# Kernel optimization log

Hardware: AMD Instinct MI355X
Metric: run time of the kernel (lower is better)

The kernel has to match this reference:

```python
import math, functools
import jax, jax.numpy as jnp
from jax import lax
import numpy as np


D_MODEL = 1024
BATCH = 8
SEQ = 4096
DEPTH = 2

GRID_W = 64
CTX_LEN = 256
EPS = 1e-6
ROPE_BASE = 10000.0
N_MOD = 6
F32 = jnp.float32
RET_HEADS = 4
RET_DK = 64
RET_DV = 128
RET_QK = RET_HEADS * RET_DK
RET_WIDTH = RET_HEADS * RET_DV
RET_CHUNK = 128
S5_WIDTH = D_MODEL - RET_WIDTH
S5_GROUP = 16
S5_GROUPS = S5_WIDTH // S5_GROUP
S5_STATE = 64
AB_CUTS = (RET_QK, 2 * RET_QK, 2 * RET_QK + RET_WIDTH, 2 * RET_QK + RET_WIDTH + S5_WIDTH)
AB_IN = 2 * RET_QK + 2 * RET_WIDTH + S5_WIDTH
HG_HEADS = 8
HG_DK = D_MODEL // HG_HEADS
HG_DV = D_MODEL // HG_HEADS
HG_CHUNK = 32
D_FF = 4 * D_MODEL
N_EVEN = (DEPTH + 1) // 2
N_ODD = DEPTH // 2


def _rmsnorm(x, g):
    xf = x.astype(F32)
    y = xf * lax.rsqrt(jnp.mean(jnp.square(xf), axis=-1, keepdims=True) + EPS)
    return (y * g.astype(F32)).astype(x.dtype)


def _head_rms(o):
    return o * lax.rsqrt(jnp.mean(jnp.square(o), axis=-1, keepdims=True) + EPS)


def _modulate(h, shift, scale):
    return h * (1.0 + scale) + shift


def _adaln(cond, w, b, n):
    return jnp.split(jax.nn.silu(cond) @ w + b, n, axis=-1)


def _sqrelu_mlp(h, w1, w2):
    return jnp.square(jax.nn.relu(h @ w1)) @ w2


def _flip(t, rev):
    return t[:, ::-1] if rev else t


def _split_heads(t, d):
    return t.astype(F32).reshape(t.shape[0], t.shape[1], -1, d)


def _grid_rope(n_tok):
    rows = n_tok // GRID_W
    row = jnp.broadcast_to(jnp.arange(rows, dtype=F32)[:, None], (rows, GRID_W)).reshape(-1)
    col = jnp.broadcast_to(jnp.arange(GRID_W, dtype=F32)[None, :], (rows, GRID_W)).reshape(-1)
    n_freq = RET_DK // 4
    inv = ROPE_BASE ** (-jnp.arange(n_freq, dtype=F32) / n_freq)
    ang = jnp.concatenate([row[:, None] * inv, col[:, None] * inv], axis=-1)
    return jnp.cos(ang), jnp.sin(ang)


def _rope(t, cos, sin):
    half = t.shape[-1] // 2
    t1, t2 = t[..., :half], t[..., half:]
    cs, sn = cos[None, :, None, :], sin[None, :, None, :]
    return jnp.concatenate([t1 * cs - t2 * sn, t1 * sn + t2 * cs], axis=-1)


def _retention_chunks(q, k, v, log_gamma, s0):
    b, n, h, _ = q.shape
    dv = v.shape[-1]
    c = min(RET_CHUNK, n)
    nc = n // c
    rs = lambda t: jnp.moveaxis(t.reshape(b, nc, c, h, t.shape[-1]), 1, 0)
    qc, kc, vc = rs(q), rs(k), rs(v)
    pos = jnp.arange(c, dtype=F32)
    diff = pos[:, None] - pos[None, :]
    decay = jnp.where(diff >= 0, jnp.exp(jnp.maximum(diff, 0.0)[None] * log_gamma[:, None, None]), 0.0)
    q_dec = jnp.exp((pos[:, None] + 1.0) * log_gamma[None])
    k_dec = jnp.exp((c - 1.0 - pos)[:, None] * log_gamma[None])
    c_dec = jnp.exp(c * log_gamma)
    att = jnp.einsum('nbihd,nbjhd->nbhij', qc, kc) * decay
    o_intra = jnp.einsum('nbhij,nbjhe->nbihe', att, vc)

    def step(s, inp):
        qn, kn, vn = inp
        o = jnp.einsum('bihd,ih,bhde->bihe', qn, q_dec, s)
        s = c_dec[None, :, None, None] * s + jnp.einsum('bjhd,jh,bjhe->bhde', kn, k_dec, vn)
        return s, o

    s_end, o_inter = lax.scan(step, s0, (qc, kc, vc))
    out = jnp.moveaxis(o_intra + o_inter, 0, 1).reshape(b, n, h, dv)
    return out, s_end


def _retention_state(k, v, log_gamma):
    n = k.shape[1]
    w = jnp.exp((n - 1.0 - jnp.arange(n, dtype=F32))[:, None] * log_gamma[None])
    return jnp.einsum('blhd,lh,blhe->bhde', k, w, v)


def _s5_discretise(a_re, a_im, log_dt, b_re, b_im):
    a_re, a_im = a_re.astype(F32), a_im.astype(F32)
    dt = jnp.exp(log_dt.astype(F32))[:, None]
    mag = jnp.exp(a_re * dt)
    ang = a_im * dt
    ab_re, ab_im = mag * jnp.cos(ang), mag * jnp.sin(ang)
    nr, ni = ab_re - 1.0, ab_im
    den = jnp.square(a_re) + jnp.square(a_im)
    fr = (nr * a_re + ni * a_im) / den
    fi = (ni * a_re - nr * a_im) / den
    b_re, b_im = b_re.astype(F32), b_im.astype(F32)
    bb_re = fr[..., None] * b_re - fi[..., None] * b_im
    bb_im = fr[..., None] * b_im + fi[..., None] * b_re
    return ab_re, ab_im, bb_re, bb_im


def _complex_affine_combine(e1, e2):
    a1r, a1i, b1r, b1i = e1
    a2r, a2i, b2r, b2i = e2
    return (a2r * a1r - a2i * a1i,
            a2r * a1i + a2i * a1r,
            a2r * b1r - a2i * b1i + b2r,
            a2r * b1i + a2i * b1r + b2i)


def _s5_scan(u, ab_re, ab_im, bb_re, bb_im, h0_re, h0_im):
    n = u.shape[1]
    x_re = jnp.einsum('blgm,gpm->blgp', u, bb_re)
    x_im = jnp.einsum('blgm,gpm->blgp', u, bb_im)
    x_re = x_re.at[:, 0].add(ab_re * h0_re - ab_im * h0_im)
    x_im = x_im.at[:, 0].add(ab_re * h0_im + ab_im * h0_re)
    shape = (1, n) + ab_re.shape
    a_re = jnp.broadcast_to(ab_re, shape)
    a_im = jnp.broadcast_to(ab_im, shape)
    _, _, h_re, h_im = lax.associative_scan(_complex_affine_combine, (a_re, a_im, x_re, x_im), axis=1)
    return h_re, h_im


def _s5_readout(h_re, h_im, c_re, c_im):
    return (jnp.einsum('blgp,gmp->blgm', h_re, c_re.astype(F32))
            - jnp.einsum('blgp,gmp->blgm', h_im, c_im.astype(F32)))


def _hgrn_gates(raw, lb):
    log_f = jnp.log(lb + (1.0 - lb) * jax.nn.sigmoid(raw))
    k = (1.0 - lb) * jax.nn.sigmoid(-raw)
    return log_f, k


def _hgrn_chunks(q, k, v, log_f, s0):
    b, n, h, _ = q.shape
    dv = v.shape[-1]
    c = min(HG_CHUNK, n)
    nc = n // c
    rs = lambda t: jnp.moveaxis(t.reshape(b, nc, c, h, t.shape[-1]), 1, 0)
    qc, kc, vc, lf = rs(q), rs(k), rs(v), rs(log_f)
    cum = jnp.cumsum(lf, axis=2)
    tot = cum[:, :, -1:]
    q_in = qc * jnp.exp(cum)
    k_in = kc * jnp.exp(-cum)
    k_out = kc * jnp.exp(tot - cum)
    mask = jnp.tril(jnp.ones((c, c), dtype=bool))
    att = jnp.where(mask, jnp.einsum('nbihd,nbjhd->nbhij', q_in, k_in), 0.0)
    o_intra = jnp.einsum('nbhij,nbjhe->nbihe', att, vc)

    def step(s, inp):
        qn, kn, vn, dn = inp
        o = jnp.einsum('bihd,bhde->bihe', qn, s)
        s = jnp.exp(dn)[:, 0, :, :, None] * s + jnp.einsum('bjhd,bjhe->bhde', kn, vn)
        return s, o

    s_end, o_inter = lax.scan(step, s0, (q_in, k_out, vc, tot))
    out = jnp.moveaxis(o_intra + o_inter, 0, 1).reshape(b, n, h, dv)
    return out, s_end


def _hgrn_state(k, v, log_f):
    cum = jnp.cumsum(log_f, axis=1)
    w = jnp.exp(cum[:, -1:] - cum)
    return jnp.einsum('blhd,blhe->bhde', k * w, v)


def _retention_s5_mixer(xl, xc, cos, sin, w_in, w_out, ret_logit, a_re, a_im, log_dt, b_re, b_im,
                        c_re, c_im, d_skip, w_glu, b_glu, ctx_out):
    b, n, _ = xl.shape
    bc, nc_tok, _ = xc.shape
    k_scale = RET_DK ** -0.5
    ql, kl, vl, ul, gl = jnp.split(xl @ w_in, AB_CUTS, axis=-1)
    if ctx_out:
        qc, kc, vc, uc, gc = jnp.split(xc @ w_in, AB_CUTS, axis=-1)
        qc = _split_heads(qc, RET_DK)
    else:
        kc, vc, uc = jnp.split(xc @ w_in[:, RET_QK:AB_CUTS[3]], [RET_QK, RET_QK + RET_WIDTH], axis=-1)
    ql = _rope(_split_heads(ql, RET_DK), cos, sin)
    kl = _rope(_split_heads(kl, RET_DK), cos, sin) * k_scale
    vl = _split_heads(vl, RET_DV)
    kc = _split_heads(kc, RET_DK) * k_scale
    vc = _split_heads(vc, RET_DV)
    ul_g = ul.astype(F32).reshape(b, n, S5_GROUPS, S5_GROUP)
    uc_g = uc.astype(F32).reshape(bc, nc_tok, S5_GROUPS, S5_GROUP)
    log_gamma = jax.nn.log_sigmoid(ret_logit.astype(F32))
    ret_zero = jnp.zeros((bc, RET_HEADS, RET_DK, RET_DV), F32)
    s5_zero = jnp.zeros((bc, S5_GROUPS, S5_STATE), F32)
    ret_l, ret_c, s5_l, s5_c = [], [], [], []
    for d in range(2):
        f = functools.partial(_flip, rev=(d == 1))
        lg = log_gamma[d]
        if ctx_out:
            o, s_ret = _retention_chunks(f(qc), f(kc), f(vc), lg, ret_zero)
            ret_c.append(f(o))
        else:
            s_ret = _retention_state(f(kc), f(vc), lg)
        o, _ = _retention_chunks(f(ql), f(kl), f(vl), lg, s_ret)
        ret_l.append(f(o))
        disc = _s5_discretise(a_re[d], a_im[d], log_dt[d], b_re[d], b_im[d])
        hc_re, hc_im = _s5_scan(f(uc_g), *disc, s5_zero, s5_zero)
        if ctx_out:
            s5_c.append(f(_s5_readout(hc_re, hc_im, c_re[d], c_im[d])))
        hl_re, hl_im = _s5_scan(f(ul_g), *disc, hc_re[:, -1], hc_im[:, -1])
        s5_l.append(f(_s5_readout(hl_re, hl_im, c_re[d], c_im[d])))

    def merge(ret, s5, g, u):
        bb, nn = u.shape[0], u.shape[1]
        r = _head_rms(ret[0] + ret[1]).reshape(bb, nn, RET_WIDTH) * jax.nn.silu(g.astype(F32))
        y = (s5[0] + s5[1]).reshape(bb, nn, S5_WIDTH) + d_skip.astype(F32) * u.astype(F32)
        y = jax.nn.gelu(y)
        y = y * jax.nn.sigmoid(y @ w_glu + b_glu)
        return jnp.concatenate([r, y], axis=-1) @ w_out

    yl = merge(ret_l, s5_l, gl, ul).astype(xl.dtype)
    yc = merge(ret_c, s5_c, gc, uc).astype(xc.dtype) if ctx_out else None
    return yl, yc


def _hgrn2_mixer(xl, xc, w_in, w_out, lower_bound, norm_g, ctx_out):
    D = D_MODEL
    bc = xc.shape[0]
    ql, ffl, fbl, il, gl = jnp.split(xl @ w_in, 5, axis=-1)
    if ctx_out:
        qc, ffc, fbc, ic, gc = jnp.split(xc @ w_in, 5, axis=-1)
        qc = _split_heads(qc, HG_DK)
    else:
        ffc, fbc, ic = jnp.split(xc @ w_in[:, D:4 * D], 3, axis=-1)
    ql = _split_heads(ql, HG_DK)
    il = _split_heads(il, HG_DV)
    ic = _split_heads(ic, HG_DV)
    raw_l, raw_c = (ffl, fbl), (ffc, fbc)
    zero = jnp.zeros((bc, HG_HEADS, HG_DK, HG_DV), F32)
    out_l, out_c = [], []
    for d in range(2):
        f = functools.partial(_flip, rev=(d == 1))
        lb = lower_bound[d].reshape(HG_HEADS, HG_DK)
# ... rest of the reference not shown
```

## Files before the change

### kernel.hip

```cpp
#include <hip/hip_runtime.h>
#include <cstdio>
#include <cstdint>

namespace pg8 {
#define PG8_LAS __attribute__((address_space(3)))
typedef unsigned short bf16_t;
typedef short bf16x8 __attribute__((ext_vector_type(8)));
typedef float f32x4 __attribute__((ext_vector_type(4)));
typedef unsigned u32x4 __attribute__((ext_vector_type(4)));
constexpr int BM = 256, BK = 64, HALF = 128, HTB = HALF * BK * 2, STAGE_BYTES = 8 * HTB, NXCD = 8, WGM = 8;

__host__ __device__ __forceinline__ int lds_byte(int r, int c) { const int st = (r >> 4) * 2 + (c >> 5), rr = r & 15, cc = c & 31, ob = rr * 64 + cc * 2; return st * 1024 + (ob ^ (((ob >> 9) & 1) << 5)); }
__host__ __device__ __forceinline__ void stage_rc(int b, int& R, int& C) { const int st = b / 1024, sb = b % 1024, swz = sb ^ (((sb >> 9) & 1) << 5); R = (st >> 1) * 16 + swz / 64; C = (st & 1) * 32 + (swz % 64) / 2; }
__host__ __device__ __forceinline__ int perm32(int rho) { const int n = rho >> 4, i = rho & 15; return 8 * (i >> 2) + 4 * n + (i & 3); }

struct Unit { int pm, pn; };
struct Gemm { const bf16_t* A; const bf16_t* Bt; int M, N, K, lda, ldb; };

struct StaticOrder {
    int nM, nN, nwg, G, c;
    __host__ __device__ void init(int M, int N, int G_, int c_) { nM = M / BM; nN = N / BM; nwg = nM * nN; G = G_; c = c_; }
    __host__ __device__ bool next(int i, Unit& u) const {
        const long L = (long)i * G + c; if (L >= nwg) return false;
        int wgid = (int)L; { const int q = nwg / NXCD, r = nwg % NXCD, xcd = wgid % NXCD, off = wgid / NXCD; wgid = (xcd < r ? xcd * (q + 1) : r * (q + 1) + (xcd - r) * q) + off; }
        const int nig = WGM * nN, gid = wgid / nig, fm = gid * WGM, gsz = (nM - fm) < WGM ? (nM - fm) : WGM;
        u.pm = fm + ((wgid % nig) % gsz); u.pn = (wgid % nig) / gsz; return true;
    }
    __device__ __forceinline__ void a_ready(const Unit&) const {}
    __device__ __forceinline__ void done(const Unit&) const {}
};

struct BatchOrder {
    int nb, tm, tn, G, c;
    __host__ __device__ void init(int nb_, int tm_, int tn_, int G_, int c_) { nb = nb_; tm = tm_; tn = tn_; G = G_; c = c_; }
    __host__ __device__ bool next(int i, Unit& u) const {
        const long L = (long)i * G + c; if (c < 0 || L >= (long)nb * tm * tn) return false;
        const int per = tm * tn, g = (int)L / per, rem = (int)L % per;
        u.pm = g * tm + rem % tm; u.pn = g * tn + rem / tm; return true;
    }
    __device__ __forceinline__ void a_ready(const Unit&) const {}
    __device__ __forceinline__ void done(const Unit&) const {}
};

__device__ __forceinline__ unsigned cvt_pk_bf16(float lo, float hi) { unsigned r; asm volatile("v_cvt_pk_bf16_f32 %0, %1, %2" : "=v"(r) : "v"(lo), "v"(hi)); return r; }

template <class Epi, class Sched, bool ALIGN_EPI = false, bool SP2 = false>
__device__ __forceinline__ void gemm_phase(PG8_LAS unsigned char* lds, const Gemm g, const Sched& S, const Epi& E) {
    int tid_ = threadIdx.x; asm volatile("" : "+v"(tid_));
    const int tid = tid_, wid = __builtin_amdgcn_readfirstlane(tid >> 6), lane = tid & 63, wr = wid >> 2, wc = wid & 3, fr = lane & 15, fq = lane >> 4;
    const int K = g.K, nt = K / BK;
    unsigned voffA[2], voffB[2];
#pragma unroll
    for (int i = 0; i < 2; ++i) { int R, C; stage_rc(tid * 16 + i * 8192, R, C); const int Rb = Epi::PERM ? ((R & ~31) + perm32(R & 31)) : R;
        voffA[i] = (unsigned)(R * g.lda + C) * 2u; voffB[i] = (unsigned)(Rb * g.ldb + C) * 2u; }
    const size_t kstep = (size_t)(BK * 2);
    const size_t hstepA = (size_t)HALF * g.lda * 2, hstepB = (size_t)HALF * g.ldb * 2;
    const size_t tstepA = 2 * hstepA, tstepB = 2 * hstepB;
    const unsigned ldsw = (unsigned)wid * 1024u;
    const int aoff = lds_byte(wr * 64 + fr, fq * 8), boff = lds_byte(wc * 32 + fr, fq * 8);
#define PG8_SA(b, h) (((b) * 2 + (h)) * HTB)
#define PG8_SB(b, h) ((4 + (b) * 2 + (h)) * HTB)
#define PG8_STAGE(bufoff, gbase, voff) do { _Pragma("unroll") for (int _i = 0; _i < 2; ++_i) \
        __builtin_amdgcn_global_load_lds((const unsigned*)((const char*)(gbase) + (voff)[_i]), (PG8_LAS unsigned*)(lds + (bufoff) + ldsw + _i * 8192), 16, 0, 0); } while (0)
#define PG8_LDA(dst, b, h) do { _Pragma("unroll") for (int m = 0; m < 4; ++m) _Pragma("unroll") for (int k = 0; k < 2; ++k) dst[m][k] = *(const PG8_LAS bf16x8*)(lds + PG8_SA(b, h) + aoff + m * 2048 + k * 1024); } while (0)
#define PG8_LDB(dst, b, h) do { _Pragma("unroll") for (int n = 0; n < 2; ++n) _Pragma("unroll") for (int k = 0; k < 2; ++k) dst[n][k] = *(const PG8_LAS bf16x8*)(lds + PG8_SB(b, h) + boff + n * 2048 + k * 1024); } while (0)
#define PG8_MMA(ai, bj, At, Bt) do { __builtin_amdgcn_s_setprio(1); _Pragma("unroll") for (int m = 0; m < 4; ++m) _Pragma("unroll") for (int n = 0; n < 2; ++n) _Pragma("unroll") for (int k = 0; k < 2; ++k) \
        acc[ai][bj][m][n] = __builtin_amdgcn_mfma_f32_16x16x32_bf16(Bt[n][k], At[m][k], acc[ai][bj][m][n], 0, 0, 0); __builtin_amdgcn_s_setprio(0); } while (0)
#define PG8_WAIT_V(n) asm volatile("s_waitcnt vmcnt(" #n ")" ::: "memory")
#define PG8_WAIT_L(n) asm volatile("s_waitcnt lgkmcnt(" #n ")" ::: "memory")
#define PG8_BAR __builtin_amdgcn_s_barrier()
#define PG8_SCHED __builtin_amdgcn_sched_barrier(0)
    Unit cur, nxt; int ui = 0;
    if (!S.next(0, cur)) return;
    f32x4 acc[2][2][4][2];
#pragma unroll
    for (int a = 0; a < 2; ++a)
#pragma unroll
        for (int b = 0; b < 2; ++b)
#pragma unroll
            for (int m = 0; m < 4; ++m)
#pragma unroll
                for (int n = 0; n < 2; ++n) acc[a][b][m][n] = (f32x4){0.f, 0.f, 0.f, 0.f};
    bf16x8 At[4][2], B0[2][2], B1[2][2];
    const char* cA = (const char*)g.A + (size_t)cur.pm * tstepA; const char* cB = (const char*)g.Bt + (size_t)cur.pn * tstepB;
    S.a_ready(cur);
    if constexpr (SP2) {
        PG8_STAGE(PG8_SB(0, 0), cB, voffB); PG8_STAGE(PG8_SB(0, 1), cB + hstepB, voffB); PG8_STAGE(PG8_SA(0, 0), cA, voffA); PG8_STAGE(PG8_SA(0, 1), cA + hstepA, voffA);
        if (wr == 1) PG8_BAR;
        PG8_WAIT_V(2); PG8_BAR;
        PG8_STAGE(PG8_SB(1, 0), cB + kstep, voffB); PG8_STAGE(PG8_SA(1, 0), cA + kstep, voffA); PG8_STAGE(PG8_SB(1, 1), cB + hstepB + kstep, voffB);
        PG8_WAIT_V(6); PG8_BAR;
    } else {
// ... 179 lines not shown
        if (old + 1u == (gen + 1u) * nloc) {
            __builtin_amdgcn_fence(__ATOMIC_RELEASE, "agent");
            asm volatile("s_waitcnt vmcnt(0)" ::: "memory");
            const unsigned og = xb_add(&bar[XB_TOP], 1u);
            const unsigned tg = og / nx;
            if (og + 1u == (tg + 1u) * nx) xb_add(&bar[XB_TOPGEN], 1u);
            else XB_SPIN(xb_ld(&bar[XB_TOPGEN]) == tg, bar);
            __builtin_amdgcn_fence(__ATOMIC_ACQUIRE, "agent");
            xb_add(&bar[XB_XGEN(b.x)], 1u);
            asm volatile("s_waitcnt vmcnt(0)" ::: "memory");
        } else {
            XB_SPIN(xb_ld(&bar[XB_XGEN(b.x)]) == gen, bar);
            __builtin_amdgcn_fence(__ATOMIC_ACQUIRE, "agent");
            asm volatile("s_waitcnt vmcnt(0)" ::: "memory");
        }
    }
    __syncthreads();
}

__device__ __forceinline__ float wave_sum(float v) {
#pragma unroll
    for (int o = 1; o < 64; o <<= 1) v += __shfl_xor(v, o);
    return v;
}
__device__ __forceinline__ float sum16(float v) {
#pragma unroll
    for (int o = 1; o < 16; o <<= 1) v += __shfl_xor(v, o);
    return v;
}

__device__ __forceinline__ int rowof(int n, int b, int dir) {
    if (n < CTXL) { const int tc = dir ? (CTXL - 1 - n) : n; return ML + b * CTXL + tc; }
    const int tl = n - CTXL; const int t = dir ? (SEQL - 1 - tl) : tl; return b * SEQL + t;
}

__device__ __forceinline__ int permqk(int n) {
    const int d = n & 63, half = d >> 5, dd = d & 31, i = dd >> 2, j = dd & 3; return (n & ~63) + 8 * i + 4 * half + j;
}
template <bool PERMQK>
__device__ __forceinline__ void p0_transpose_item(const float* W, int K, int N, bf16* WT, LAS float* scr, int item, int lane) {
    const int nblk = N / 32, kb = item / nblk, nb = item % nblk, k0 = 64 * kb, n0 = 32 * nb;
#pragma unroll 8
    for (int i = 0; i < 32; ++i) { const int kk = 2 * i + (lane >> 5); scr[kk * 33 + (lane & 31)] = W[(size_t)(k0 + kk) * N + n0 + (lane & 31)]; }
    LDS_WAIT(); asm volatile("" ::: "memory");
    const int c = lane & 7;
#pragma unroll
    for (int j = 0; j < 4; ++j) { const int n = (lane >> 3) + 8 * j; const LAS float* s = scr + (8 * c) * 33 + n;
        v4u o; o.x = pk2(s[0 * 33], s[1 * 33]); o.y = pk2(s[2 * 33], s[3 * 33]); o.z = pk2(s[4 * 33], s[5 * 33]); o.w = pk2(s[6 * 33], s[7 * 33]);
        int nd = n0 + n; if (PERMQK && nd < 512) nd = permqk(nd);
        *(GAS v4u*)(WT + (size_t)nd * K + k0 + 8 * c) = o; }
    LDS_WAIT(); asm volatile("" ::: "memory");
}

__device__ __forceinline__ void norm_mod_rows(const float* hl, const float* hc, int nrows, const float* g, const float* mod, int shift_off, int scale_off, bf16* XN, int gw, int NGW, int lane) {
    for (int row = gw; row < nrows; row += NGW) {
        const float* xr = row < ML ? hl + (size_t)row * DM : hc + (size_t)(row - ML) * DM;
        const int mr = row < ML ? (row >> 12) : 8;
        const f32x4* x4 = (const f32x4*)xr + lane;
        f32x4 v[4]; float s = 0.f;
#pragma unroll
        for (int j = 0; j < 4; ++j) { v[j] = x4[64 * j]; s += (v[j].x * v[j].x + v[j].y * v[j].y) + (v[j].z * v[j].z + v[j].w * v[j].w); }
        const float rstd = 1.0f / sqrtf(wave_sum(s) * (1.f / DM) + EPSN);
        const f32x4* g4 = (const f32x4*)g + lane; const f32x4* sc4 = (const f32x4*)(mod + (size_t)mr * NMOD + scale_off) + lane; const f32x4* sh4 = (const f32x4*)(mod + (size_t)mr * NMOD + shift_off) + lane;
        unsigned long long* o8 = (unsigned long long*)(XN + (size_t)row * DM) + lane;
#pragma unroll
        for (int j = 0; j < 4; ++j) { const f32x4 gg = g4[64 * j], sc = sc4[64 * j], sh = sh4[64 * j];
            const f32x4 y = (v[j] * rstd) * gg * (sc + 1.0f) + sh;
            o8[64 * j] = (unsigned long long)pk2(y.x, y.y) | ((unsigned long long)pk2(y.z, y.w) << 32); }
    }
}
__device__ __forceinline__ void final_norm_rows(float* h, const float* g, int gw, int NGW, int lane) {
    for (int row = gw; row < ML; row += NGW) {
        f32x4* x4 = (f32x4*)(h + (size_t)row * DM) + lane;
        f32x4 v[4]; float s = 0.f;
#pragma unroll
        for (int j = 0; j < 4; ++j) { v[j] = x4[64 * j]; s += (v[j].x * v[j].x + v[j].y * v[j].y) + (v[j].z * v[j].z + v[j].w * v[j].w); }
        const float rstd = 1.0f / sqrtf(wave_sum(s) * (1.f / DM) + EPSN);
        const f32x4* g4 = (const f32x4*)g + lane;
#pragma unroll
        for (int j = 0; j < 4; ++j) x4[64 * j] = (v[j] * rstd) * g4[64 * j];
    }
}
__device__ __forceinline__ void unpack8(const v4u w, float (&o)[8]) { o[0] = bflo(w.x); o[1] = bfhi(w.x); o[2] = bflo(w.y); o[3] = bfhi(w.y); o[4] = bflo(w.z); o[5] = bfhi(w.z); o[6] = bflo(w.w); o[7] = bfhi(w.w); }
__device__ __forceinline__ v4u pack8(const float (&o)[8]) { v4u w; w.x = pk2(o[0], o[1]); w.y = pk2(o[2], o[3]); w.z = pk2(o[4], o[5]); w.w = pk2(o[6], o[7]); return w; }

__device__ __forceinline__ void merge1_rows(bf16* OS, const unsigned char* ws, const bf16* P1, const float* hgn, int gw, int NGW, int lane) {
    for (int row = gw; row < ML; row += NGW) {
#pragma unroll
        for (int half = 0; half < 2; ++half) {
            const int c0 = half * 512 + lane * 8;
            const v4u ow = *(const v4u*)(OS + (size_t)row * 1024 + c0), gw4 = *(const v4u*)(P1 + (size_t)row * 5120 + 4096 + c0);
            const v4u ob = *(const v4u*)((const bf16*)(ws + ws_ob(row >> 12)) + (size_t)(row & (SEQL - 1)) * 1024 + c0);
            const f32x4 n0 = *(const f32x4*)(hgn + (c0 & 127)), n1 = *(const f32x4*)(hgn + (c0 & 127) + 4);
            float o[8], gg[8], o2[8]; unpack8(ow, o); unpack8(gw4, gg); unpack8(ob, o2);
            float ss = 0.f;
#pragma unroll
            for (int i = 0; i < 8; ++i) o[i] += o2[i];
#pragma unroll
            for (int i = 0; i < 8; ++i) ss += o[i] * o[i];
            const float rs = 1.0f / sqrtf(sum16(ss) * (1.f / 128.f) + EPSN);
            const float nn[8] = {n0.x, n0.y, n0.z, n0.w, n1.x, n1.y, n1.z, n1.w};
            float r[8];
#pragma unroll
            for (int i = 0; i < 8; ++i) r[i] = o[i] * rs * nn[i] * siluf_(gg[i]);
            *(v4u*)(OS + (size_t)row * 1024 + c0) = pack8(r);
        }
    }
}

using pg8::Unit; using pg8::HALF; using pg8::BM;
__device__ __forceinline__ v4u pack2x4(const f32x4 v0, const f32x4 v1) { v4u w; w.x = pg8::cvt_pk_bf16(v0[0], v0[1]); w.y = pg8::cvt_pk_bf16(v0[2], v0[3]); w.z = pg8::cvt_pk_bf16(v1[0], v1[1]); w.w = pg8::cvt_pk_bf16(v1[2], v1[3]); return w; }

struct EpiProj0 {
    static constexpr bool PERM = true, AFTER_DRAIN = false;
// ... 22 lines not shown
                        const f32x4 hi = (f32x4){v0[0] * ca[1] + v1[0] * ca[0], v0[1] * ca[3] + v1[1] * ca[2], v0[2] * cb[1] + v1[2] * cb[0], v0[3] * cb[3] + v1[3] * cb[2]};
                        v0 = lo; v1 = hi; }
                    v0 = v0 * sc; v1 = v1 * sc;
                    const v4u w = pack2x4(v0, v1);
                    if (isu) { const int c = col0 + bj * HALF - 1024, g5 = c >> 4, m0 = c & 15;
                        *(v4u*)(UA + ((size_t)(g5 * S5RP + r5) * S5K + i5 * 16 + m0)) = w; }
                    else *(v4u*)(rowp + bj * HALF) = w; } }
    }
};
struct EpiGlu {
    static constexpr bool PERM = true, AFTER_DRAIN = false;
    const bf16* Y; const float* b; bf16* Z;
    __device__ __forceinline__ void operator()(const f32x4 (&acc)[2][2][4][2], const Unit& u, int wr, int wc, int fr, int fq) const {
        const int row0 = u.pm * BM + wr * 64 + fr, col0 = u.pn * BM + wc * 32 + 8 * fq;
        f32x4 bv[2][2];
#pragma unroll
        for (int bj = 0; bj < 2; ++bj)
#pragma unroll
            for (int n = 0; n < 2; ++n) bv[bj][n] = *(const f32x4*)(b + col0 + bj * HALF + 4 * n);
#pragma unroll
        for (int ai = 0; ai < 2; ++ai)
#pragma unroll
            for (int m = 0; m < 4; ++m) { const int row = row0 + ai * HALF + m * 16;
#pragma unroll
                for (int bj = 0; bj < 2; ++bj) { const int col = col0 + bj * HALF;
                    const v4u yw = *(const v4u*)(Y + (size_t)row * 512 + col); float yy[8]; unpack8(yw, yy);
                    const f32x4 a0 = acc[ai][bj][m][0] + bv[bj][0], a1 = acc[ai][bj][m][1] + bv[bj][1];
                    const f32x4 z0 = (f32x4){yy[0] * sigmoidf_(a0[0]), yy[1] * sigmoidf_(a0[1]), yy[2] * sigmoidf_(a0[2]), yy[3] * sigmoidf_(a0[3])};
                    const f32x4 z1 = (f32x4){yy[4] * sigmoidf_(a1[0]), yy[5] * sigmoidf_(a1[1]), yy[6] * sigmoidf_(a1[2]), yy[7] * sigmoidf_(a1[3])};
                    *(v4u*)(Z + (size_t)row * 1024 + col) = pack2x4(z0, z1); } }
    }
};
struct EpiResid {
    static constexpr bool PERM = false, AFTER_DRAIN = false;
    const float* baseL; const float* baseC; float* outL; float* outC; const float* gate;
    __device__ __forceinline__ void operator()(const f32x4 (&acc)[2][2][4][2], const Unit& u, int wr, int wc, int fr, int fq) const {
        const bool ctx = u.pm >= ML / BM; const int mr = ctx ? 8 : (u.pm >> 4);
        const int row0 = (ctx ? u.pm - ML / BM : u.pm) * BM + wr * 64 + fr, col0 = u.pn * BM + wc * 32 + 4 * fq;
        const float* B = ctx ? baseC : baseL; float* Oo = ctx ? outC : outL;
        f32x4 gv[2][2];
#pragma unroll
        for (int bj = 0; bj < 2; ++bj)
#pragma unroll
            for (int n = 0; n < 2; ++n) gv[bj][n] = *(const f32x4*)(gate + (size_t)mr * NMOD + col0 + bj * HALF + n * 16);
#pragma unroll
        for (int ai = 0; ai < 2; ++ai)
#pragma unroll
            for (int m = 0; m < 4; ++m) { const size_t off = (size_t)(row0 + ai * HALF + m * 16) * DM + col0;
#pragma unroll
                for (int bj = 0; bj < 2; ++bj)
#pragma unroll
                    for (int n = 0; n < 2; ++n) { const f32x4 bs = *(const f32x4*)(B + off + bj * HALF + n * 16);
                        *(f32x4*)(Oo + off + bj * HALF + n * 16) = bs + gv[bj][n] * acc[ai][bj][m][n]; } }
    }
};
struct EpiSqrelu {
    static constexpr bool PERM = true, AFTER_DRAIN = false;
    bf16* O;
    __device__ __forceinline__ void operator()(const f32x4 (&acc)[2][2][4][2], const Unit& u, int wr, int wc, int fr, int fq) const {
        const int row0 = u.pm * BM + wr * 64 + fr, col0 = u.pn * BM + wc * 32 + 8 * fq;
#pragma unroll
        for (int ai = 0; ai < 2; ++ai)
#pragma unroll
            for (int m = 0; m < 4; ++m) { bf16* rowp = O + (size_t)(row0 + ai * HALF + m * 16) * DFF + col0;
#pragma unroll
                for (int bj = 0; bj < 2; ++bj) { f32x4 v0 = acc[ai][bj][m][0], v1 = acc[ai][bj][m][1];
                    v0 = __builtin_elementwise_max(v0, (f32x4){0.f, 0.f, 0.f, 0.f}); v1 = __builtin_elementwise_max(v1, (f32x4){0.f, 0.f, 0.f, 0.f});
                    *(v4u*)(rowp + bj * HALF) = pack2x4(v0 * v0, v1 * v1); } }
    }
};
struct EpiProj1 {
    static constexpr bool PERM = true, AFTER_DRAIN = false;
    bf16* O; const float* LB;
    __device__ __forceinline__ void operator()(const f32x4 (&acc)[2][2][4][2], const Unit& u, int wr, int wc, int fr, int fq) const {
        const int row0 = u.pm * BM + wr * 64 + fr, col0 = u.pn * BM + wc * 32 + 8 * fq;
        const int kind = u.pn >> 2;
        const bool gatek = (kind == 1) || (kind == 2);
        f32x4 lb[2][2];
#pragma unroll
        for (int bj = 0; bj < 2; ++bj)
#pragma unroll
            for (int n = 0; n < 2; ++n) lb[bj][n] = gatek ? *(const f32x4*)(LB + (size_t)(kind - 1) * 1024 + ((col0 + bj * HALF) & 1023) + 4 * n) : (f32x4){0.f, 0.f, 0.f, 0.f};
#pragma unroll
        for (int ai = 0; ai < 2; ++ai)
#pragma unroll
            for (int m = 0; m < 4; ++m) { bf16* rowp = O + (size_t)(row0 + ai * HALF + m * 16) * 5120 + col0;
#pragma unroll
                for (int bj = 0; bj < 2; ++bj) { const f32x4 v0 = acc[ai][bj][m][0], v1 = acc[ai][bj][m][1];
                    v4u w;
                    if (gatek) {
                        float l0[4], l1[4];
#pragma unroll
                        for (int i = 0; i < 4; ++i) { l0[i] = __logf(lb[bj][0][i] + (1.0f - lb[bj][0][i]) * sigmoidf_(v0[i])); l1[i] = __logf(lb[bj][1][i] + (1.0f - lb[bj][1][i]) * sigmoidf_(v1[i])); }
                        w.x = pk_f16(l0[0], l0[1]); w.y = pk_f16(l0[2], l0[3]); w.z = pk_f16(l1[0], l1[1]); w.w = pk_f16(l1[2], l1[3]);
                    } else w = pack2x4(v0, v1);
                    *(v4u*)(rowp + bj * HALF) = w; } }
    }
};

struct EpiHloc {
    static constexpr bool PERM = false, AFTER_DRAIN = false;
    float* C;
    __device__ __forceinline__ void operator()(const f32x4 (&acc)[2][2][4][2], const Unit& u, int wr, int wc, int fr, int fq) const {
        const int row0 = u.pm * BM + wr * 64 + fr, col0 = wc * 32 + 4 * fq;
#pragma unroll
        for (int ai = 0; ai < 2; ++ai)
// ... 389 lines not shown
            if (r < 2 * I_1) { const int l = r / I_1; p0_transpose_item<false>(args.in[I_W1] + (size_t)l * 1024 * 4096, 1024, 4096, l ? W1t1 : W1t0, scr, r % I_1, lane); continue; } r -= 2 * I_1;
            if (r < 2 * I_2) { const int l = r / I_2; p0_transpose_item<false>(args.in[I_W2] + (size_t)l * 1024 * 4096, 4096, 1024, l ? W2t1 : W2t0, scr, r % I_2, lane); continue; } r -= 2 * I_2;
            if (r < I_H) { p0_transpose_item<false>(args.in[I_HGWIN], 1024, 5120, Whg, scr, r, lane); continue; } r -= I_H;
            p0_transpose_item<false>(args.in[I_HGWOUT], 1024, 1024, Whgo, scr, r, lane);
        }
        __syncthreads();
        if ((int)blockIdx.x < 96) {
            LAS float* Ssil = (LAS float*)lds; LAS float* red = (LAS float*)(lds + 36864);
            for (int i = tid; i < 9 * 1024; i += NWAVES * 64) { const int r = i >> 10, k = i & 1023; const float v = r < 8 ? args.in[I_C][r * 1024 + k] : args.in[I_CCTX][k]; Ssil[i] = v / (1.0f + expf(-v)); }
            __syncthreads();
            for (int it = blockIdx.x; it < 96; it += G) {
                const int l = it / 48, col0 = (it % 48) * 128, cgp = tid & 31, ksl = tid >> 5;
                const float* W = args.in[I_WMOD] + (size_t)l * 1024 * NMOD + col0 + 4 * cgp;
                f32x4 a[9];
#pragma unroll
                for (int r = 0; r < 9; ++r) a[r] = (f32x4){0.f, 0.f, 0.f, 0.f};
                for (int kk = 0; kk < 64; ++kk) { const int k = ksl * 64 + kk; const f32x4 w = *(const f32x4*)(W + (size_t)k * NMOD);
#pragma unroll
                    for (int r = 0; r < 9; ++r) a[r] += w * Ssil[r * 1024 + k]; }
#pragma unroll
                for (int r = 0; r < 9; ++r) *(LAS f32x4*)(red + (ksl * 9 + r) * 128 + 4 * cgp) = a[r];
                __syncthreads();
                for (int o = tid; o < 9 * 128; o += NWAVES * 64) { const int r = o >> 7, cc = o & 127; float s = args.in[I_BMOD][l * NMOD + col0 + cc];
                    for (int q = 0; q < 16; ++q) s += red[(q * 9 + r) * 128 + cc];
                    MOD[(size_t)(l * 9 + r) * NMOD + col0 + cc] = s; }
                __syncthreads();
            }
        }
        { const int first = G >= 128 ? 96 : 0, nb_ = G >= 128 ? 32 : G;
          if ((int)blockIdx.x >= first && (int)blockIdx.x < first + nb_) { __syncthreads();
            for (int g5 = (int)blockIdx.x - first; g5 < 32; g5 += nb_)
                s5_tables_item(lds, g5, args.in[I_S5ARE], args.in[I_S5AIM], args.in[I_S5DT], args.in[I_S5BRE], args.in[I_S5BIM], args.in[I_S5CRE], args.in[I_S5CIM], Bc, Ws5); } }
        const int gt = gw * 64 + lane, NT = NGW * 64;
        for (int i = gt; i < SEQL * 32; i += NT) { const int t = i >> 5, dd = i & 31; const float inv = powf(10000.0f, -(float)(dd & 15) / 16.0f);
            const float a = (dd < 16 ? (float)(t >> 6) : (float)(t & 63)) * inv; CS[2 * i] = cosf(a); CS[2 * i + 1] = sinf(a); }
        for (int i = gt; i < 2 * 32 * 64; i += NT) {
            const float dt = expf(args.in[I_S5DT][i >> 6]); const float are = args.in[I_S5ARE][i], aim = args.in[I_S5AIM][i];
            const float mag = expf(are * dt), ang = aim * dt; const float abr = mag * cosf(ang), abi = mag * sinf(ang);
            const float nr = abr - 1.0f, ni = abi, den = are * are + aim * aim; const float fr = (nr * are + ni * aim) / den, fi = (ni * are - nr * aim) / den;
            AB[i] = (f32x2){abr, abi}; (void)fr; (void)fi;
        }
        for (int i = gt; i < 2 * 1024; i += NT) { const int d = i >> 10, j = i & 1023; const float x0 = args.in[I_HGLB][(d * 2 + 0) * 1024 + j], x1 = args.in[I_HGLB][(d * 2 + 1) * 1024 + j];
            const float mx = fmaxf(x0, x1), e0 = expf(x0 - mx), e1 = expf(x1 - mx); const float g0 = e0 / (e0 + e1), g1 = e1 / (e0 + e1); LB[i] = (g0 + g1) - g0; }
    }
    GRID_BAR();
    norm_mod_rows(args.in[I_X], args.in[I_CTX], MT, args.in[I_NMIX], MOD, 0, DM, XN, gw, NGW, lane);
    GRID_BAR();
    { pg8::Gemm g{XN, Win0, MT, 2048, 1024, 1024, 1024}; pg8::StaticOrder S; S.init(MT, 2048, G, (int)blockIdx.x); EpiProj0 E{P0b, CS, UA};
      pg8::gemm_phase<EpiProj0, pg8::StaticOrder, true, true>(lds + RING_OFF, g, S, E); }
    GRID_BAR();
    { pg8::Gemm g{UA, Ws5, 32 * S5RP, 32 * 256, 512, S5K, 512}; pg8::BatchOrder S; S.init(32, 5, 1, G, (int)blockIdx.x); EpiHloc E{HLOC};
      pg8::gemm_phase<EpiHloc, pg8::BatchOrder, true, true>(lds + RING_OFF, g, S, E);
      __syncthreads();
      for (int it = (int)blockIdx.x; it < 32 * RCH; it += G) ret_passA_item(lds, it, P0b, args.in[I_RETL], ULOC); }
    GRID_BAR();
    s5_scan(HLOC, UA, AB, gw, NGW, lane);
    ret_scan(ULOC, SIN, args.in[I_RETL], gw * 64 + lane, NGW * 64);
    GRID_BAR();
    { pg8::Gemm g{UA, Bc, 32 * S5RP, 32 * 512, S5K, S5K, S5K}; pg8::BatchOrder S; S.init(32, 5, 2, G, (int)blockIdx.x); EpiS5Out E{UA, args.in[I_S5D], Yb};
      pg8::gemm_phase<EpiS5Out, pg8::BatchOrder, true, true>(lds + RING_OFF, g, S, E);
      __syncthreads();
      for (int it = (int)blockIdx.x; it < 32 * RCH; it += G) ret_passC_item(lds, it, P0b, args.in[I_RETL], SIN, RZ); }
    GRID_BAR();
    { pg8::Gemm g{Yb, Wglu, MT, 512, 512, 512, 512}; pg8::StaticOrder S; S.init(MT, 512, G, (int)blockIdx.x); EpiGlu E{Yb, args.in[I_S5BGLU], RZ + 512};
      pg8::gemm_phase<EpiGlu, pg8::StaticOrder, true, true>(lds + RING_OFF, g, S, E); }
    GRID_BAR();
    { pg8::Gemm g{RZ, Wout0, MT, 1024, 1024, 1024, 1024}; pg8::StaticOrder S; S.init(MT, 1024, G, (int)blockIdx.x); EpiResid E{args.in[I_X], args.in[I_CTX], OUT, HC, MOD + 2 * DM};
      pg8::gemm_phase<EpiResid, pg8::StaticOrder, true, true>(lds + RING_OFF, g, S, E); }
    GRID_BAR();
    norm_mod_rows(OUT, HC, MT, args.in[I_NMLP], MOD, 3 * DM, 4 * DM, XN, gw, NGW, lane);
    GRID_BAR();
    { pg8::Gemm g{XN, W1t0, MT, DFF, 1024, 1024, 1024}; pg8::StaticOrder S; S.init(MT, DFF, G, (int)blockIdx.x); EpiSqrelu E{Hb};
      pg8::gemm_phase<EpiSqrelu, pg8::StaticOrder, true, true>(lds + RING_OFF, g, S, E); }
    GRID_BAR();
    { pg8::Gemm g{Hb, W2t0, MT, 1024, DFF, DFF, DFF}; pg8::StaticOrder S; S.init(MT, 1024, G, (int)blockIdx.x); EpiResid E{OUT, HC, OUT, HC, MOD + 5 * DM};
      pg8::gemm_phase<EpiResid, pg8::StaticOrder, true, true>(lds + RING_OFF, g, S, E); }
    GRID_BAR();
    const float* MOD1 = MOD + (size_t)9 * NMOD;
    norm_mod_rows(OUT, HC, MT, args.in[I_NMIX] + DM, MOD1, 0, DM, XN, gw, NGW, lane);
    GRID_BAR();
    { pg8::Gemm g{XN, Whg, MT, 5120, 1024, 1024, 1024}; pg8::StaticOrder S; S.init(MT, 5120, G, (int)blockIdx.x); EpiProj1 E{P1b, LB};
      pg8::gemm_phase<EpiProj1, pg8::StaticOrder, true, true>(lds + RING_OFF, g, S, E); }
    GRID_BAR();
    for (int i = blockIdx.x; i < 256; i += G) hgrn_item(lds, i, P1b, OS, ws);
    GRID_BAR();
    merge1_rows(OS, ws, P1b, args.in[I_HGNORM], gw, NGW, lane);
    GRID_BAR();
    { pg8::Gemm g{OS, Whgo, ML, 1024, 1024, 1024, 1024}; pg8::StaticOrder S; S.init(ML, 1024, G, (int)blockIdx.x); EpiResid E{OUT, HC, OUT, HC, MOD1 + 2 * DM};
      pg8::gemm_phase<EpiResid, pg8::StaticOrder, true, true>(lds + RING_OFF, g, S, E); }
    GRID_BAR();
    norm_mod_rows(OUT, HC, ML, args.in[I_NMLP] + DM, MOD1, 3 * DM, 4 * DM, XN, gw, NGW, lane);
    GRID_BAR();
    { pg8::Gemm g{XN, W1t1, ML, DFF, 1024, 1024, 1024}; pg8::StaticOrder S; S.init(ML, DFF, G, (int)blockIdx.x); EpiSqrelu E{Hb};
      pg8::gemm_phase<EpiSqrelu, pg8::StaticOrder, true, true>(lds + RING_OFF, g, S, E); }
    GRID_BAR();
    { pg8::Gemm g{Hb, W2t1, ML, 1024, DFF, DFF, DFF}; pg8::StaticOrder S; S.init(ML, 1024, G, (int)blockIdx.x); EpiResid E{OUT, HC, OUT, HC, MOD1 + 5 * DM};
      pg8::gemm_phase<EpiResid, pg8::StaticOrder, true, true>(lds + RING_OFF, g, S, E); }
    GRID_BAR();
    final_norm_rows(OUT, args.in[I_NFIN], gw, NGW, lane);
}

extern "C" void kernel_launch(void* const* d_in, const int* in_sizes, int n_in, void* d_out, int out_size, void* d_ws, size_t ws_size, hipStream_t stream) {
    static int grid = 0;
    if (grid == 0) {
        if (n_in != 28 || in_sizes[0] != ML * DM || out_size != ML * DM || ws_size < WS_END) { fprintf(stderr, "kernel_launch: unexpected shapes (n_in %d, in0 %d, out %d, ws %zu)\n", n_in, n_in > 0 ? in_sizes[0] : -1, out_size, ws_size); grid = -1; return; }
        int dev = 0, cus = 0, per_cu = 0;
        if (hipGetDevice(&dev) != hipSuccess || hipDeviceGetAttribute(&cus, hipDeviceAttributeMultiprocessorCount, dev) != hipSuccess) { grid = -1; return; }
        if (hipFuncSetAttribute((const void*)mk_fwd, hipFuncAttributeMaxDynamicSharedMemorySize, LDS_BYTES) != hipSuccess) { fprintf(stderr, "kernel_launch: hipFuncSetAttribute failed\n"); grid = -1; return; }
        if (hipOccupancyMaxActiveBlocksPerMultiprocessor(&per_cu, (const void*)mk_fwd, NWAVES * 64, LDS_BYTES) != hipSuccess || per_cu < 1) { fprintf(stderr, "kernel_launch: occupancy query says %d blocks per CU\n", per_cu); }
        (void)hipGetLastError();
        grid = cus;
    }
    if (grid < 0) return;
    if (hipMemsetAsync((char*)d_ws + WS_CTL, 0, CTL_ZERO_BYTES, stream) != hipSuccess) return;
    Args a{};
    for (int i = 0; i < 28; ++i) a.in[i] = (const float*)d_in[i];
    a.out = (float*)d_out; a.ws = (unsigned char*)d_ws;
    hipLaunchKernelGGL(mk_fwd, dim3(grid), dim3(NWAVES * 64), LDS_BYTES, stream, a);
}
```

Measured before the change: 2.852 ms.

## Split-K the context-row GEMMs into slabs and use atomic work queues for retention passes

The context rows of the Wout0 and W2t0 GEMMs are no longer tiled alongside the main rows. They are computed as split-K partial products (4 and 8 slices) written to fp32 slabs in workspace. The following norm_mod_rows pass sums those slabs, applies the gate and the residual, and writes HC before normalizing. This is meant to spread the small context GEMM over more workgroups and cut tail imbalance. Separately, the retention passA and passC loops switch from a static stride to an atomic-counter dynamic queue, at the cost of extra slab memory traffic and atomics.

```diff
diff --git a/kernel.hip b/kernel.hip
--- a/kernel.hip
+++ b/kernel.hip
@@ -38,6 +38,13 @@
         const int per = tm * tn, g = (int)L / per, rem = (int)L % per;
         u.pm = g * tm + rem % tm; u.pn = g * tn + rem / tm; return true;
     }
+    __device__ __forceinline__ void a_ready(const Unit&) const {}
+    __device__ __forceinline__ void done(const Unit&) const {}
+};
+
+struct SingleUnit {
+    int pm, pn; bool valid;
+    __host__ __device__ bool next(int i, Unit& u) const { if (i != 0 || !valid) return false; u.pm = pm; u.pn = pn; return true; }
     __device__ __forceinline__ void a_ready(const Unit&) const {}
     __device__ __forceinline__ void done(const Unit&) const {}
 };
@@ -323,14 +330,27 @@
     LDS_WAIT(); asm volatile("" ::: "memory");
 }
 
-__device__ __forceinline__ void norm_mod_rows(const float* hl, const float* hc, int nrows, const float* g, const float* mod, int shift_off, int scale_off, bf16* XN, int gw, int NGW, int lane) {
+__device__ __forceinline__ void norm_mod_rows(const float* hl, const float* hc, int nrows, const float* g, const float* mod, int shift_off, int scale_off, bf16* XN, int gw, int NGW, int lane,
+                                              const float* slabs = nullptr, int nsl = 0, const float* cgate = nullptr, float* hcw = nullptr) {
     for (int row = gw; row < nrows; row += NGW) {
         const float* xr = row < ML ? hl + (size_t)row * DM : hc + (size_t)(row - ML) * DM;
         const int mr = row < ML ? (row >> 12) : 8;
         const f32x4* x4 = (const f32x4*)xr + lane;
         f32x4 v[4]; float s = 0.f;
 #pragma unroll
-        for (int j = 0; j < 4; ++j) { v[j] = x4[64 * j]; s += (v[j].x * v[j].x + v[j].y * v[j].y) + (v[j].z * v[j].z + v[j].w * v[j].w); }
+        for (int j = 0; j < 4; ++j) v[j] = x4[64 * j];
+        if (nsl > 0 && row >= ML) {
+            const f32x4* p4 = (const f32x4*)(slabs + (size_t)(row - ML) * DM) + lane; const f32x4* g4c = (const f32x4*)cgate + lane;
+            f32x4 a[4] = {(f32x4){0.f, 0.f, 0.f, 0.f}, (f32x4){0.f, 0.f, 0.f, 0.f}, (f32x4){0.f, 0.f, 0.f, 0.f}, (f32x4){0.f, 0.f, 0.f, 0.f}};
+            for (int k = 0; k < nsl; ++k) {
+#pragma unroll
+                for (int j = 0; j < 4; ++j) a[j] += p4[(size_t)k * (MC * DM / 4) + 64 * j]; }
+            f32x4* w4 = (f32x4*)(hcw + (size_t)(row - ML) * DM) + lane;
+#pragma unroll
+            for (int j = 0; j < 4; ++j) { v[j] = v[j] + g4c[64 * j] * a[j]; w4[64 * j] = v[j]; }
+        }
+#pragma unroll
+        for (int j = 0; j < 4; ++j) s += (v[j].x * v[j].x + v[j].y * v[j].y) + (v[j].z * v[j].z + v[j].w * v[j].w);
         const float rstd = 1.0f / sqrtf(wave_sum(s) * (1.f / DM) + EPSN);
         const f32x4* g4 = (const f32x4*)g + lane; const f32x4* sc4 = (const f32x4*)(mod + (size_t)mr * NMOD + scale_off) + lane; const f32x4* sh4 = (const f32x4*)(mod + (size_t)mr * NMOD + shift_off) + lane;
         unsigned long long* o8 = (unsigned long long*)(XN + (size_t)row * DM) + lane;
@@ -459,6 +479,21 @@
 #pragma unroll
                     for (int n = 0; n < 2; ++n) { const f32x4 bs = *(const f32x4*)(B + off + bj * HALF + n * 16);
                         *(f32x4*)(Oo + off + bj * HALF + n * 16) = bs + gv[bj][n] * acc[ai][bj][m][n]; } }
+    }
+};
+struct EpiPart {
+    static constexpr bool PERM = false, AFTER_DRAIN = false;
+    float* C;
+    __device__ __forceinline__ void operator()(const f32x4 (&acc)[2][2][4][2], const Unit& u, int wr, int wc, int fr, int fq) const {
+        const int row0 = u.pm * BM + wr * 64 + fr, col0 = u.pn * BM + wc * 32 + 4 * fq;
+#pragma unroll
+        for (int ai = 0; ai < 2; ++ai)
+#pragma unroll
+            for (int m = 0; m < 4; ++m) { float* rowp = C + (size_t)(row0 + ai * HALF + m * 16) * DM + col0;
+#pragma unroll
+                for (int bj = 0; bj < 2; ++bj)
+#pragma unroll
+                    for (int n = 0; n < 2; ++n) *(f32x4*)(rowp + bj * HALF + n * 16) = acc[ai][bj][m][n]; }
     }
 };
 struct EpiSqrelu {
@@ -954,7 +989,10 @@
     { pg8::Gemm g{UA, Ws5, 32 * S5RP, 32 * 256, 512, S5K, 512}; pg8::BatchOrder S; S.init(32, 5, 1, G, (int)blockIdx.x); EpiHloc E{HLOC};
       pg8::gemm_phase<EpiHloc, pg8::BatchOrder, true, true>(lds + RING_OFF, g, S, E);
       __syncthreads();
-      for (int it = (int)blockIdx.x; it < 32 * RCH; it += G) ret_passA_item(lds, it, P0b, args.in[I_RETL], ULOC); }
+      for (;;) {
+          if (tid == 0) MISC[16] = __hip_atomic_fetch_add((unsigned*)ctl + 1024, 1u, __ATOMIC_RELAXED, __HIP_MEMORY_SCOPE_AGENT);
+          __syncthreads(); const int it = (int)MISC[16]; if (it >= 32 * RCH) break;
+          ret_passA_item(lds, it, P0b, args.in[I_RETL], ULOC); } }
     GRID_BAR();
     s5_scan(HLOC, UA, AB, gw, NGW, lane);
     ret_scan(ULOC, SIN, args.in[I_RETL], gw * 64 + lane, NGW * 64);
@@ -962,24 +1000,35 @@
     { pg8::Gemm g{UA, Bc, 32 * S5RP, 32 * 512, S5K, S5K, S5K}; pg8::BatchOrder S; S.init(32, 5, 2, G, (int)blockIdx.x); EpiS5Out E{UA, args.in[I_S5D], Yb};
       pg8::gemm_phase<EpiS5Out, pg8::BatchOrder, true, true>(lds + RING_OFF, g, S, E);
       __syncthreads();
-      for (int it = (int)blockIdx.x; it < 32 * RCH; it += G) ret_passC_item(lds, it, P0b, args.in[I_RETL], SIN, RZ); }
+      for (;;) {
+          if (tid == 0) MISC[16] = __hip_atomic_fetch_add((unsigned*)ctl + 1088, 1u, __ATOMIC_RELAXED, __HIP_MEMORY_SCOPE_AGENT);
+          __syncthreads(); const int it = (int)MISC[16]; if (it >= 32 * RCH) break;
+          ret_passC_item(lds, it, P0b, args.in[I_RETL], SIN, RZ); } }
     GRID_BAR();
     { pg8::Gemm g{Yb, Wglu, MT, 512, 512, 512, 512}; pg8::StaticOrder S; S.init(MT, 512, G, (int)blockIdx.x); EpiGlu E{Yb, args.in[I_S5BGLU], RZ + 512};
       pg8::gemm_phase<EpiGlu, pg8::StaticOrder, true, true>(lds + RING_OFF, g, S, E); }
     GRID_BAR();
-    { pg8::Gemm g{RZ, Wout0, MT, 1024, 1024, 1024, 1024}; pg8::StaticOrder S; S.init(MT, 1024, G, (int)blockIdx.x); EpiResid E{args.in[I_X], args.in[I_CTX], OUT, HC, MOD + 2 * DM};
-      pg8::gemm_phase<EpiResid, pg8::StaticOrder, true, true>(lds + RING_OFF, g, S, E); }
-    GRID_BAR();
-    norm_mod_rows(OUT, HC, MT, args.in[I_NMLP], MOD, 3 * DM, 4 * DM, XN, gw, NGW, lane);
+    float* SLAB0 = (float*)(ws + WS_BIG);
+    float* SLAB1 = (float*)(ws + WS_BIG + 272 * MiB);
+    { pg8::Gemm g{RZ, Wout0, ML, 1024, 1024, 1024, 1024}; pg8::StaticOrder S; S.init(ML, 1024, G, (int)blockIdx.x); EpiResid E{args.in[I_X], args.in[I_CTX], OUT, HC, MOD + 2 * DM};
+      pg8::gemm_phase<EpiResid, pg8::StaticOrder, true, true>(lds + RING_OFF, g, S, E);
+      const int p = (int)blockIdx.x, sk = p & 3, tile = p >> 2;
+      pg8::Gemm gp{RZ + (size_t)ML * 1024 + sk * 256, Wout0 + sk * 256, MC, 1024, 256, 1024, 1024}; pg8::SingleUnit SU{tile & 7, tile >> 3, p < 128}; EpiPart EP{SLAB0 + (size_t)sk * MC * DM};
+      pg8::gemm_phase<EpiPart, pg8::SingleUnit, true, true>(lds + RING_OFF, gp, SU, EP); }
+    GRID_BAR();
+    norm_mod_rows(OUT, args.in[I_CTX], MT, args.in[I_NMLP], MOD, 3 * DM, 4 * DM, XN, gw, NGW, lane, SLAB0, 4, MOD + (size_t)8 * NMOD + 2 * DM, HC);
     GRID_BAR();
     { pg8::Gemm g{XN, W1t0, MT, DFF, 1024, 1024, 1024}; pg8::StaticOrder S; S.init(MT, DFF, G, (int)blockIdx.x); EpiSqrelu E{Hb};
       pg8::gemm_phase<EpiSqrelu, pg8::StaticOrder, true, true>(lds + RING_OFF, g, S, E); }
     GRID_BAR();
-    { pg8::Gemm g{Hb, W2t0, MT, 1024, DFF, DFF, DFF}; pg8::StaticOrder S; S.init(MT, 1024, G, (int)blockIdx.x); EpiResid E{OUT, HC, OUT, HC, MOD + 5 * DM};
-      pg8::gemm_phase<EpiResid, pg8::StaticOrder, true, true>(lds + RING_OFF, g, S, E); }
+    { pg8::Gemm g{Hb, W2t0, ML, 1024, DFF, DFF, DFF}; pg8::StaticOrder S; S.init(ML, 1024, G, (int)blockIdx.x); EpiResid E{OUT, HC, OUT, HC, MOD + 5 * DM};
+      pg8::gemm_phase<EpiResid, pg8::StaticOrder, true, true>(lds + RING_OFF, g, S, E);
+      const int p = (int)blockIdx.x, sk = p & 7, tile = p >> 3;
+      pg8::Gemm gp{Hb + (size_t)ML * DFF + sk * 512, W2t0 + sk * 512, MC, 1024, 512, DFF, DFF}; pg8::SingleUnit SU{tile & 7, tile >> 3, p < 256}; EpiPart EP{SLAB1 + (size_t)sk * MC * DM};
+      pg8::gemm_phase<EpiPart, pg8::SingleUnit, true, true>(lds + RING_OFF, gp, SU, EP); }
     GRID_BAR();
     const float* MOD1 = MOD + (size_t)9 * NMOD;
-    norm_mod_rows(OUT, HC, MT, args.in[I_NMIX] + DM, MOD1, 0, DM, XN, gw, NGW, lane);
+    norm_mod_rows(OUT, HC, MT, args.in[I_NMIX] + DM, MOD1, 0, DM, XN, gw, NGW, lane, SLAB1, 8, MOD + (size_t)8 * NMOD + 5 * DM, HC);
     GRID_BAR();
     { pg8::Gemm g{XN, Whg, MT, 5120, 1024, 1024, 1024}; pg8::StaticOrder S; S.init(MT, 5120, G, (int)blockIdx.x); EpiProj1 E{P1b, LB};
       pg8::gemm_phase<EpiProj1, pg8::StaticOrder, true, true>(lds + RING_OFF, g, S, E); }
```

After: 2.718 ms. -4.7%, faster.
